# Performance work log

Hardware: AMD Instinct MI355X
Metric: run time of the kernel (lower is better)

Reference implementation:

```python
import math
import jax, jax.numpy as jnp
from jax import lax
import numpy as np

D_MODEL = 1024
BATCH = 4
SEQ = 4096
DEPTH = 2
DEC_BATCH = 8
DEC_SEQ = 64
PAST_LEN = 1024

CHUNK = 64
DA_HEADS = 4
DA_HEAD_DIM = 64
DA_VDIM = 2 * DA_HEAD_DIM
DA_WIDTH = DA_HEADS * DA_VDIM
ML_HEADS = 4
ML_HEAD_DIM = 64
ML_WIDTH = ML_HEADS * ML_HEAD_DIM
ML_CONV = 4
CM_GROUPS = 4
CM_WIDTH = 256
CM_GROUP_DIM = CM_WIDTH // CM_GROUPS
CM_CHUNK = 128
MIX_WIDTH = DA_WIDTH + ML_WIDTH + CM_WIDTH
SPLIT_SIZES = (DA_WIDTH, DA_WIDTH, DA_WIDTH, ML_WIDTH, ML_WIDTH, ML_WIDTH, ML_HEADS, ML_HEADS, CM_WIDTH, CM_WIDTH)
IN_WIDTH = sum(SPLIT_SIZES)
PEER_HEADS = 8
PEER_KEYS = 128
PEER_EXPERTS = PEER_KEYS * PEER_KEYS
PEER_QDIM = 256
PEER_HALF = PEER_QDIM // 2
PEER_TOPK = 16
PEER_BLOCK = 128
REL_BUCKETS = 32
REL_MAX_DIST = 128
QBLOCK = 128
EPS = 1e-6
NEG_INF = -1e30


def rmsnorm(x, g):
    xf = x.astype(jnp.float32)
    y = xf * lax.rsqrt(jnp.mean(xf * xf, axis=-1, keepdims=True) + EPS)
    return (y * g.astype(jnp.float32)).astype(x.dtype)


def split_proj(p):
    offs = [int(o) for o in np.cumsum(SPLIT_SIZES)[:-1]]
    return jnp.split(p, offs, axis=-1)


def rel_bucket(rel):
    half = REL_BUCKETS // 2
    max_exact = half // 2
    ret = jnp.where(rel > 0, half, 0)
    n = jnp.abs(rel)
    nf = jnp.maximum(n, 1).astype(jnp.float32)
    large = max_exact + (jnp.log(nf / max_exact) / math.log(REL_MAX_DIST / max_exact)
                         * (half - max_exact)).astype(jnp.int32)
    large = jnp.minimum(large, half - 1)
    return ret + jnp.where(n < max_exact, n, large)


def rel_bias(q_pos, k_pos, table):
    b = rel_bucket(k_pos[None, :] - q_pos[:, None])
    return jnp.transpose(table[b], (2, 0, 1)).astype(jnp.float32)


def diff_weights(q, k, bias, mask, lam):
    s = jnp.einsum('bqhcd,bkhcd->bhcqk', q, k).astype(jnp.float32) * (DA_HEAD_DIM ** -0.5)
    s = s + bias[None, :, None]
    if mask is not None:
        s = jnp.where(mask, s, NEG_INF)
    p = jax.nn.softmax(s, axis=-1)
    return p[:, :, 0] - lam * p[:, :, 1]


def diff_attention_prompt(q, k, v, rel_table, lam):
    B, S = q.shape[0], q.shape[1]
    nb = S // QBLOCK
    kk = k.reshape(B, S, DA_HEADS, 2, DA_HEAD_DIM)
    k_pos = jnp.arange(S)
    qb = jnp.moveaxis(q.reshape(B, nb, QBLOCK, DA_HEADS, 2, DA_HEAD_DIM), 1, 0)

    def block(args):
        qi, bi = args
        q_pos = bi * QBLOCK + jnp.arange(QBLOCK)
        mask = (k_pos[None, :] // CHUNK) <= (q_pos[:, None] // CHUNK)
        a = diff_weights(qi, kk, rel_bias(q_pos, k_pos, rel_table), mask, lam)
        return jnp.einsum('bhqk,bkhv->bqhv', a.astype(v.dtype), v)

    o = lax.map(block, (qb, jnp.arange(nb)))
    return jnp.moveaxis(o, 0, 1).reshape(B, S, DA_HEADS, DA_VDIM)


def diff_attention_step(q, k_all, v_all, rel_table, lam, past_len):
    B, L = q.shape[0], q.shape[1]
    K = k_all.shape[1]
    kk = k_all.reshape(B, K, DA_HEADS, 2, DA_HEAD_DIM)
    q_pos = past_len + jnp.arange(L)
    k_pos = jnp.arange(K)
    a = diff_weights(q, kk, rel_bias(q_pos, k_pos, rel_table), None, lam)
    return jnp.einsum('bhqk,bkhv->bqhv', a.astype(v_all.dtype), v_all)


def causal_conv(x, prev, w, b):
    L = x.shape[1]
    xp = jnp.concatenate([prev, x], axis=1)
    y = b
    for i in range(ML_CONV):
        y = y + xp[:, i:i + L] * w[i]
    return y, xp[:, xp.shape[1] - (ML_CONV - 1):]


def mlstm_chunk(state, inp):
    C, n, m = state
    q, k, v, ig, lf = inp
    L = q.shape[2]
    F = jnp.cumsum(lf, axis=-1)
    causal = jnp.tril(jnp.ones((L, L), dtype=bool))
    D = jnp.where(causal, F[..., :, None] - F[..., None, :] + ig[..., None, :], NEG_INF)
    inter = F + m[..., None]
    m_t = jnp.maximum(inter, jnp.max(D, axis=-1))
    Sw = jnp.einsum('bhtd,bhsd->bhts', q, k) * jnp.exp(D - m_t[..., None])
    iw = jnp.exp(inter - m_t)
    num = jnp.einsum('bhts,bhsv->bhtv', Sw, v) + iw[..., None] * jnp.einsum('bhtd,bhdv->bhtv', q, C)
    den = jnp.sum(Sw, axis=-1) + iw * jnp.einsum('bhtd,bhd->bht', q, n)
    h = num / jnp.maximum(jnp.abs(den), jnp.exp(-m_t))[..., None]
    FL = F[..., -1]
    tail = FL[..., None] - F + ig
    m_new = jnp.maximum(FL + m, jnp.max(tail, axis=-1))
    wc = jnp.exp(FL + m - m_new)
    ws = jnp.exp(tail - m_new[..., None])
    C_new = wc[..., None, None] * C + jnp.einsum('bhs,bhsd,bhsv->bhdv', ws, k, v)
    n_new = wc[..., None] * n + jnp.einsum('bhs,bhsd->bhd', ws, k)
    return (C_new, n_new, m_new), h


def peer(x2d, w_q, sub_keys, u_tab, v_tab):
    T = x2d.shape[0]
    Tp = ((T + PEER_BLOCK - 1) // PEER_BLOCK) * PEER_BLOCK
    xb = jnp.pad(x2d, ((0, Tp - T), (0, 0))).reshape(Tp // PEER_BLOCK, PEER_BLOCK, D_MODEL)
    keys = sub_keys.astype(jnp.float32)

    def block(xi):
        q = (xi @ w_q).astype(jnp.float32).reshape(PEER_BLOCK, PEER_HEADS, PEER_QDIM)
        q = q * lax.rsqrt(jnp.mean(q * q, axis=-1, keepdims=True) + EPS)
        q = q.reshape(PEER_BLOCK, PEER_HEADS, 2, PEER_HALF)
        s = jnp.einsum('thcd,hckd->thck', q, keys)
        v1, i1 = lax.top_k(s[:, :, 0], PEER_TOPK)
        v2, i2 = lax.top_k(s[:, :, 1], PEER_TOPK)
        cand = (v1[..., :, None] + v2[..., None, :]).reshape(PEER_BLOCK, PEER_HEADS, PEER_TOPK * PEER_TOPK)
        vs, ci = lax.top_k(cand, PEER_TOPK)
        e = (jnp.take_along_axis(i1, ci // PEER_TOPK, axis=-1) * PEER_KEYS
             + jnp.take_along_axis(i2, ci % PEER_TOPK, axis=-1))
        g = jax.nn.softmax(vs, axis=-1)
        act = jax.nn.gelu(jnp.einsum('thkd,td->thk', u_tab[e], xi).astype(jnp.float32), approximate=False)
        return jnp.einsum('thk,thkd->td', (g * act).astype(v_tab.dtype), v_tab[e])

    y = lax.map(block, xb).reshape(Tp, D_MODEL)
    return y[:T]


def layer(x, past, l, rel_table, norm1_g, w_in, da_lambda, da_subln_g, ml_conv_w, ml_conv_b,
          ml_wq, ml_wk, ml_gate_b, ml_norm_g, ml_skip, cm_norm_g, cm_ws, cm_b, w_out,
          norm2_g, peer_wq, peer_keys, peer_u, peer_v):
    B, L = x.shape[0], x.shape[1]
    f32 = jnp.float32
    lam_init = 0.8 - 0.6 * math.exp(-0.3 * l)
    xn = rmsnorm(x, norm1_g)
    qa, ka, va, mc, mv, mo, mi, mf, cu, cv = split_proj(xn @ w_in)

    q = qa.reshape(B, L, DA_HEADS, 2, DA_HEAD_DIM)
    k_rows = ka.reshape(B, L, DA_HEADS, 2 * DA_HEAD_DIM)
    v_rows = va.reshape(B, L, DA_HEADS, DA_VDIM)
    lp = da_lambda.astype(f32)
    lam = jnp.exp(jnp.sum(lp[0] * lp[1])) - jnp.exp(jnp.sum(lp[2] * lp[3])) + lam_init
    if past is None:
        o_da = diff_attention_prompt(q, k_rows, v_rows, rel_table, lam)
    else:
        past_k, past_v = past[0], past[1]
        k_all = jnp.concatenate([past_k, k_rows], axis=1)
        v_all = jnp.concatenate([past_v, v_rows], axis=1)
        o_da = diff_attention_step(q, k_all, v_all, rel_table, lam, past_k.shape[1])
    o_da = (rmsnorm(o_da, da_subln_g) * (1.0 - lam_init)).reshape(B, L, DA_WIDTH)

    prev = jnp.zeros((B, ML_CONV - 1, ML_WIDTH), x.dtype) if past is None else past[5]
    cc, conv_new = causal_conv(mc, prev, ml_conv_w, ml_conv_b)
    cc = jax.nn.silu(cc)
    cch = cc.reshape(B, L, ML_HEADS, ML_HEAD_DIM)
    qm = jnp.einsum('blhd,hde->bhle', cch, ml_wq).astype(f32)
    km = jnp.einsum('blhd,hde->bhle', cch, ml_wk).astype(f32) * (ML_HEAD_DIM ** -0.5)
    vm = jnp.transpose(mv.reshape(B, L, ML_HEADS, ML_HEAD_DIM), (0, 2, 1, 3)).astype(f32)
    ig = jnp.transpose((mi + ml_gate_b[0]).astype(f32), (0, 2, 1))
    lf = jax.nn.log_sigmoid(jnp.transpose((mf + ml_gate_b[1]).astype(f32), (0, 2, 1)))
    if past is None:
        nc = L // CHUNK
        state0 = (jnp.zeros((B, ML_HEADS, ML_HEAD_DIM, ML_HEAD_DIM), f32),
                  jnp.zeros((B, ML_HEADS, ML_HEAD_DIM), f32),
                  jnp.zeros((B, ML_HEADS), f32))

        def to_chunks(t):
            return jnp.moveaxis(t.reshape(t.shape[:2] + (nc, CHUNK) + t.shape[3:]), 2, 0)

        (C_new, n_new, m_new), hs = lax.scan(
            mlstm_chunk, state0,
            (to_chunks(qm), to_chunks(km), to_chunks(vm), to_chunks(ig), to_chunks(lf)))
        h = jnp.moveaxis(hs, 0, 2).reshape(B, ML_HEADS, L, ML_HEAD_DIM)
    else:
        (C_new, n_new, m_new), h = mlstm_chunk(
            (past[2].astype(f32), past[3].astype(f32), past[4].astype(f32)), (qm, km, vm, ig, lf))
    h = jnp.transpose(h, (0, 2, 1, 3))
    hn = rmsnorm(h, ml_norm_g.reshape(ML_HEADS, ML_HEAD_DIM)).reshape(B, L, ML_WIDTH).astype(x.dtype)
    o_ml = (hn + ml_skip * cc) * jax.nn.sigmoid(mo)

    u = jax.nn.gelu(cu, approximate=False)
    vcm = rmsnorm(jax.nn.gelu(cv, approximate=False), cm_norm_g)
    ws = cm_ws * jnp.tril(jnp.ones((CM_CHUNK, CM_CHUNK), cm_ws.dtype))
    vg = vcm.reshape(B, L, CM_GROUPS, CM_GROUP_DIM)
    if past is None:
        nchunk = L // CM_CHUNK
        vgc = vg.reshape(B, nchunk, CM_CHUNK, CM_GROUPS, CM_GROUP_DIM)
        mixed = jnp.einsum('gts,bnsgd->bntgd', ws, vgc) + cm_b.T[None, None, :, :, None]
        mixed = mixed.reshape(B, L, CM_WIDTH)
    else:
        mixed = jnp.einsum('gts,bsgd->btgd', ws[:, :L, :L], vg) + cm_b[:, :L].T[None, :, :, None]
        mixed = mixed.reshape(B, L, CM_WIDTH)
    o_cm = u * mixed

    x = x + jnp.concatenate([o_da, o_ml, o_cm], axis=-1) @ w_out
# ... rest of the reference not shown
```

## Files before the change

kernel.hip:

```cpp
#include <hip/hip_runtime.h>
#include <hip/hip_cooperative_groups.h>
#include <cstdio>
#include <cstdint>

namespace cg = cooperative_groups;

typedef unsigned short bf16_t;
typedef __attribute__((ext_vector_type(8))) __bf16 bf16x8;
typedef __attribute__((ext_vector_type(2))) __bf16 bf16x2;
typedef __attribute__((ext_vector_type(16))) float f32x16;
typedef __attribute__((ext_vector_type(2))) float f32x2;

#define D_MODEL 1024
#define NTOK 16896
#define NPROMPT 16384
#define SEQ 4096
#define NIN 2816
#define EPS 1e-6f
#define LOG2E 1.4426950408889634f
#define SKEYS 1088
#define NCU_UNITS 1056

constexpr size_t O_Y_P = 0;
constexpr size_t O_Y_S = O_Y_P + 16777216;
// ... 627 lines not shown
        int4* dst = reinterpret_cast<int4*>(p.tl() + (((size_t)(mt * 128 + tk) * 16 + nt) * 2 + hl) * 16);
        dst[0] = make_int4(L[0], L[1], L[2], L[3]); dst[1] = make_int4(L[4], L[5], L[6], L[7]);
        dst[2] = make_int4(L[8], L[9], L[10], L[11]); dst[3] = make_int4(L[12], L[13], L[14], L[15]);
      }
      __syncthreads();
    } else if (EPI != EPI_WIN) {
#pragma unroll
      for (int i = 0; i < 2; ++i)
#pragma unroll
        for (int j = 0; j < 2; ++j)
#pragma unroll
          for (int r = 0; r < 16; ++r) {
            int t = mt * 128 + wm * 64 + i * 32 + (r & 3) + 8 * (r >> 2) + 4 * lh;
            int n = nt * 128 + wn * 64 + j * 32 + lr;
            gemm_store<EPI>(p, l, t, n, acc[i][j][r]);
          }
    } else {
      const int seg = nt >> 2;
#pragma unroll
      for (int i = 0; i < 2; ++i)
#pragma unroll
        for (int j = 0; j < 2; ++j) {
          const int n = nt * 128 + wn * 64 + j * 32 + lr;
          if (nt < 4) {
#pragma unroll
            for (int r = 0; r < 16; ++r) {
              int t = mt * 128 + wm * 64 + i * 32 + (r & 3) + 8 * (r >> 2) + 4 * lh;
              p.Qb()[(size_t)t * 512 + n] = f2bf(acc[i][j][r] * (0.125f * LOG2E));
            }
          } else if (nt < 8) {
            const int n2 = n - 512;
#pragma unroll
            for (int r = 0; r < 16; ++r) {
              int t = mt * 128 + wm * 64 + i * 32 + (r & 3) + 8 * (r >> 2) + 4 * lh;
              float v = acc[i][j][r];
              if (t < NPROMPT) {
                p.out[O_K_P + (size_t)l * (4 * 4096 * 512) + (size_t)t * 512 + n2] = v;
                p.Kb()[(size_t)t * 512 + n2] = f2bf(v);
              } else {
                int ts = t - NPROMPT, b = ts >> 6, ii = ts & 63;
                p.out[O_K_S + (size_t)l * (8 * 64 * 512) + (size_t)ts * 512 + n2] = v;
                p.Kbs()[((size_t)(l * 8 + b) * SKEYS + 1024 + ii) * 512 + n2] = f2bf(v);
              }
            }
          } else if (nt < 12) {
            const int n2 = n - 1024, h = n2 >> 7, dv = n2 & 127;
#pragma unroll
            for (int rg = 0; rg < 4; ++rg) {
              int tb = mt * 128 + wm * 64 + i * 32 + 8 * rg + 4 * lh;
              float v0 = acc[i][j][rg * 4 + 0], v1 = acc[i][j][rg * 4 + 1], v2 = acc[i][j][rg * 4 + 2], v3 = acc[i][j][rg * 4 + 3];
              uint2 pk = make_uint2(pack2(v0, v1), pack2(v2, v3));
              int posblk = 2 * lh + (rg & 1);
              if (tb < NPROMPT) {
                float* o = p.out + O_V_P + (size_t)l * (4 * 4096 * 512) + (size_t)tb * 512 + n2;
                o[0] = v0; o[512] = v1; o[1024] = v2; o[1536] = v3;
                int b = tb >> 12, s = tb & 4095;
                int pos = (s & ~15) + posblk * 4;
                *reinterpret_cast<uint2*>(p.Vt() + ((size_t)(b * 4 + h) * 128 + dv) * SEQ + pos) = pk;
              } else {
                int ts = tb - NPROMPT, b = ts >> 6, ii = ts & 63;
                float* o = p.out + O_V_S + (size_t)l * (8 * 64 * 512) + (size_t)ts * 512 + n2;
                o[0] = v0; o[512] = v1; o[1024] = v2; o[1536] = v3;
                int pos = 1024 + (ii & ~15) + posblk * 4;
                *reinterpret_cast<uint2*>(p.Vts() + ((size_t)((l * 8 + b) * 4 + h) * 128 + dv) * SKEYS + pos) = pk;
              }
            }
          } else {
            const int n2 = n - 1536;
            const bool act = (n >= 2304);
#pragma unroll
            for (int r = 0; r < 16; ++r) {
              int t = mt * 128 + wm * 64 + i * 32 + (r & 3) + 8 * (r >> 2) + 4 * lh;
              float v = acc[i][j][r];
              if (act) v = gelu_exact(v);
              p.P5()[(size_t)t * 1280 + n2] = v;
            }
          }
        }
      (void)seg;
    }
  }
}

__device__ __forceinline__ void ph_attn(const Params& p, int l, char* smem, int bid, int nblk) {
  const int tid = tid_opaque(), lane = tid & 63, w = tid >> 6;
  const int c = w >> 1, qhalf = w & 1, lr = lane & 31, lh = lane >> 5;
  float* sLut = reinterpret_cast<float*>(smem + 65536);
  float* sO2 = reinterpret_cast<float*>(smem);
  const float lam = p.lam()[l];
  const float lam_init = 0.8f - 0.6f * expf(-0.3f * (float)l);

  for (int uu = bid; uu < 1056; uu += nblk) {
    int b, h, qc, S, qrow0; const bf16_t *Kbase, *Vbase;
    bool samp = false; int u2 = uu;
    if (uu >= 752 && uu < 784) samp = true; else if (uu >= 784) u2 = uu - 32;
    if (!samp) {
      qc = 63 - (u2 >> 4); int bh = u2 & 15; b = bh >> 2; h = bh & 3; S = SEQ;
      Kbase = p.Kb() + (size_t)b * SEQ * 512 + h * 128;
      Vbase = p.Vt() + (size_t)(b * 4 + h) * 128 * SEQ;
      qrow0 = b * SEQ + qc * 64;
    } else {
      int us = uu - 752; b = us >> 2; h = us & 3; qc = 16; S = SKEYS;
      Kbase = p.Kbs() + (size_t)(l * 8 + b) * SKEYS * 512 + h * 128;
      Vbase = p.Vts() + (size_t)((l * 8 + b) * 4 + h) * 128 * SKEYS;
      qrow0 = NPROMPT + b * 64;
    }
    const int ntiles = qc + 1;
    __syncthreads();
    sLut[tid] = p.lut()[h * 256 + tid];
    if (tid < 128) sLut[256 + tid] = p.da_subln_g()[l * 128 + tid];
    bf16x8 qf[4];
    {
      const bf16_t* qrow = p.Qb() + (size_t)(qrow0 + qhalf * 32 + lr) * 512 + h * 128 + c * 64 + lh * 8;
#pragma unroll
      for (int ks = 0; ks < 4; ++ks) qf[ks] = as_bf16x8(*reinterpret_cast<const uint4*>(qrow + ks * 16));
    }
    f32x16 o[4];
#pragma unroll
    for (int d = 0; d < 4; ++d)
#pragma unroll
      for (int r = 0; r < 16; ++r) o[d][r] = 0.f;
    float m_run = -1e30f, l_run = 0.f;
    const float c15 = p.lut()[h * 256];

    const char* Kt = reinterpret_cast<const char*>(Kbase);
    const char* Vb = reinterpret_cast<const char*>(Vbase);
    const int g_r8 = lane >> 3, g_pc = lane & 7;
#define ATTN_STAGE(KT, BUF)                                                                                         \
  _Pragma("unroll") for (int j = 0; j < 4; ++j) {                                                                   \
    const int I = w * 4 + j;                                                                                        \
    const int rk = (I & 7) * 8 + g_r8;                                                                              \
    const unsigned kof = (unsigned)rk * 1024u + (unsigned)(I >> 3) * 128u + (unsigned)((g_pc ^ ((rk >> 1) & 7)) * 16); \
    __builtin_amdgcn_global_load_lds((const unsigned*)(Kt + (size_t)(KT) * 65536 + kof),                            \
                                     (LAS unsigned*)(smem + (BUF) * 32768 + I * 1024 + lane * 16), 16, 0, 0);       \
    const int rv = I * 8 + g_r8;                                                                                    \
    const unsigned vof = (unsigned)rv * (unsigned)(S * 2) + (unsigned)((g_pc ^ ((rv >> 1) & 7)) * 16);              \
    __builtin_amdgcn_global_load_lds((const unsigned*)(Vb + (size_t)(KT) * 128 + vof),                              \
                                     (LAS unsigned*)(smem + (BUF) * 32768 + 16384 + I * 1024 + lane * 16), 16, 0, 0); \
  }
    ATTN_STAGE(0, 0)
    __syncthreads();
    for (int kt = 0; kt < ntiles; ++kt) {
      const int buf = kt & 1;
      if (kt + 1 < ntiles) { ATTN_STAGE(kt + 1, buf ^ 1) }
      const char* sK = smem + buf * 32768;
      const char* sV = sK + 16384;
      f32x16 s[2];
      {
        bf16x8 kf[2][4];
#pragma unroll
        for (int kb = 0; kb < 2; ++kb)
#pragma unroll
          for (int ks = 0; ks < 4; ++ks) {
            int row = kb * 32 + lr; int pc = (ks * 2 + lh) ^ ((row >> 1) & 7);
            kf[kb][ks] = as_bf16x8(*reinterpret_cast<const uint4*>(sK + c * 8192 + row * 128 + pc * 16));
          }
        __builtin_amdgcn_sched_barrier(0);
#pragma unroll
        for (int kb = 0; kb < 2; ++kb) {
#pragma unroll
          for (int r = 0; r < 16; ++r) s[kb][r] = 0.f;
#pragma unroll
          for (int ks = 0; ks < 4; ++ks) s[kb] = __builtin_amdgcn_mfma_f32_32x32x16_bf16(kf[kb][ks], qf[ks], s[kb], 0, 0, 0);
        }
      }
      bf16x8 vfa[2][4];
#pragma unroll
      for (int k2 = 0; k2 < 2; ++k2)
#pragma unroll
        for (int d = 0; d < 4; ++d) {
          int row = d * 32 + lr; int pc = (k2 * 2 + lh) ^ ((row >> 1) & 7);
          vfa[k2][d] = as_bf16x8(*reinterpret_cast<const uint4*>(sV + row * 128 + pc * 16));
        }
      __builtin_amdgcn_sched_barrier(0);
      float boff = c15;
// ... 12 lines not shown
        for (int r = 0; r < 16; ++r) mx = fmaxf(mx, s[kb][r]);
      mx = swap32_max(mx) + boff;
      if (__any(mx > m_run)) {
        const float m_new = fmaxf(m_run, mx);
        const float alpha = __builtin_amdgcn_exp2f(m_run - m_new);
        m_run = m_new;
        l_run *= alpha;
#pragma unroll
        for (int d = 0; d < 4; ++d)
#pragma unroll
          for (int r = 0; r < 16; ++r) o[d][r] *= alpha;
      }
      const float eoff = boff - m_run;
      float ps = 0.f;
#pragma unroll
      for (int kb = 0; kb < 2; ++kb)
#pragma unroll
        for (int r = 0; r < 16; ++r) { float pv = __builtin_amdgcn_exp2f(s[kb][r] + eoff); s[kb][r] = pv; ps += pv; }
      l_run += ps;
      bf16x8 pf[4];
#pragma unroll
      for (int ks2 = 0; ks2 < 4; ++ks2) {
        const int kb = ks2 >> 1, sh = (ks2 & 1) * 8;
        uint4 pw = make_uint4(pack2(s[kb][sh + 0], s[kb][sh + 1]), pack2(s[kb][sh + 2], s[kb][sh + 3]),
                              pack2(s[kb][sh + 4], s[kb][sh + 5]), pack2(s[kb][sh + 6], s[kb][sh + 7]));
        pf[ks2] = as_bf16x8(pw);
      }
      __builtin_amdgcn_sched_barrier(0);
#define ATTN_VREAD(DST, K2)                                                                        \
  _Pragma("unroll") for (int d = 0; d < 4; ++d) {                                                  \
    int row = d * 32 + lr; int pc = ((K2) * 2 + lh) ^ ((row >> 1) & 7);                            \
    DST[d] = as_bf16x8(*reinterpret_cast<const uint4*>(sV + row * 128 + pc * 16));                 \
  }
#define ATTN_PV(SRC, K2) \
  _Pragma("unroll") for (int d = 0; d < 4; ++d) o[d] = __builtin_amdgcn_mfma_f32_32x32x16_bf16(SRC[d], pf[K2], o[d], 0, 0, 0);
      bf16x8 vfc[4];
      ATTN_VREAD(vfc, 2)
      ATTN_PV(vfa[0], 0)
      __builtin_amdgcn_sched_barrier(0);
      ATTN_VREAD(vfa[0], 3)
      ATTN_PV(vfa[1], 1)
      __builtin_amdgcn_sched_barrier(0);
      ATTN_PV(vfc, 2)
      ATTN_PV(vfa[0], 3)
      __syncthreads();
    }
    int lane_e = lane; asm volatile("" : "+v"(lane_e));
    const int lr_e = lane_e & 31, lh_e = lane_e >> 5;
    float lt = swap32_sum(l_run);
    float inv = 1.f / lt;
    __syncthreads();
    if (c == 1) {
#pragma unroll
      for (int d = 0; d < 4; ++d)
#pragma unroll
        for (int r = 0; r < 16; ++r) sO2[(qhalf * 64 + d * 16 + r) * 64 + lane_e] = o[d][r] * inv;
    }
    __syncthreads();
    if (c == 0) {
      float ss = 0.f;
#pragma unroll
      for (int d = 0; d < 4; ++d)
#pragma unroll
        for (int r = 0; r < 16; ++r) {
          float v = o[d][r] * inv - lam * sO2[(qhalf * 64 + d * 16 + r) * 64 + lane_e];
          o[d][r] = v; ss += v * v;
        }
      ss = swap32_sum(ss);
      const float rn = rsqrtf(ss * (1.f / 128.f) + EPS) * (1.f - lam_init);
      const float* gs = sLut + 256;
      bf16_t* orow = p.xn() + (size_t)(qrow0 + qhalf * 32 + lr_e) * 1024 + h * 128;
#pragma unroll
      for (int d = 0; d < 4; ++d)
#pragma unroll
        for (int rg = 0; rg < 4; ++rg) {
          int dv = d * 32 + 8 * rg + 4 * lh_e;
          float4 g4 = *reinterpret_cast<const float4*>(gs + dv);
          uint2 pk = make_uint2(pack2(o[d][rg * 4 + 0] * rn * g4.x, o[d][rg * 4 + 1] * rn * g4.y),
                                pack2(o[d][rg * 4 + 2] * rn * g4.z, o[d][rg * 4 + 3] * rn * g4.w));
          *reinterpret_cast<uint2*>(orow + dv) = pk;
        }
    }
  }
}


template <int K>
__device__ __forceinline__ void mfma32_f32(f32x16& acc, const float* a, int a_rs, int a_ks, const float* b, int b_ks, int b_js, int lane) {
  const float* ap = a + (lane & 31) * a_rs + (lane >> 5) * a_ks;
  const float* bp = b + (lane >> 5) * b_ks + (lane & 31) * b_js;
#pragma unroll 8
  for (int k = 0; k < K; k += 2) acc = __builtin_amdgcn_mfma_f32_32x32x2f32(ap[k * a_ks], bp[k * b_ks], acc, 0, 0, 0);
}
__device__ __forceinline__ void zero16(f32x16& a) {
#pragma unroll
  for (int r = 0; r < 16; ++r) a[r] = 0.f;
}

__device__ __forceinline__ void ph_mlconv(const Params& p, int l, char* smem, int bid, int nblk) {
  const int tid = tid_opaque();
  float* s_mc = reinterpret_cast<float*>(smem);
  float* s_cc = s_mc + 67 * 64;
  float* s_wq = s_cc + 64 * 65;
  float* s_wk = s_wq + 4096;
  for (int u = bid; u < 264 * 4; u += nblk) {
    const int ci = u >> 2, h = u & 3;
    int token0, bq; bool samp = ci >= 256;
    if (!samp) token0 = ci * 64; else token0 = NPROMPT + (ci - 256) * 64;
    bq = samp ? (ci - 256) : (ci >> 6);
    const int cidx = samp ? 0 : (ci & 63);
    __syncthreads();
    for (int i = tid; i < 67 * 64; i += 256) {
      int r = i >> 6, d = i & 63;
      float v;
      if (r >= 3) v = p.P5()[(size_t)(token0 + r - 3) * 1280 + h * 64 + d];
      else if (samp) v = p.st_conv()[((size_t)(l * 8 + bq) * 3 + r) * 256 + h * 64 + d];
      else if (cidx == 0) v = 0.f;
      else v = p.P5()[(size_t)(token0 + r - 3) * 1280 + h * 64 + d];
      s_mc[i] = v;
    }
    for (int i = tid; i < 4096; i += 256) {
      s_wq[i] = p.ml_wq()[(size_t)(l * 4 + h) * 4096 + i];
      s_wk[i] = p.ml_wk()[(size_t)(l * 4 + h) * 4096 + i];
    }
    __syncthreads();
    {
      const int d = tid & 63, t0 = tid >> 6;
      const int ch = h * 64 + d;
      const float w0 = p.ml_conv_w()[(l * 4 + 0) * 256 + ch], w1 = p.ml_conv_w()[(l * 4 + 1) * 256 + ch];
      const float w2 = p.ml_conv_w()[(l * 4 + 2) * 256 + ch], w3 = p.ml_conv_w()[(l * 4 + 3) * 256 + ch];
      const float bb = p.ml_conv_b()[l * 256 + ch];
      for (int t = t0; t < 64; t += 4) {
        float y = bb + w0 * s_mc[t * 64 + d] + w1 * s_mc[(t + 1) * 64 + d] + w2 * s_mc[(t + 2) * 64 + d] + w3 * s_mc[(t + 3) * 64 + d];
        y = y * sigmoidf_(y);
        s_cc[t * 65 + d] = y;
        p.cc()[(size_t)(token0 + t) * 256 + ch] = y;
      }
      if (samp || cidx == 63) {
        if (tid < 192) {
          int r = tid >> 6;
          float v = s_mc[(64 + r) * 64 + d];
          if (samp) p.out[O_CONV_S + ((size_t)(l * 8 + bq) * 3 + r) * 256 + ch] = v;
          else p.out[O_CONV_P + ((size_t)(l * 4 + bq) * 3 + r) * 256 + ch] = v;
        }
      }
    }
    __syncthreads();
    {
      const int lane = tid & 63, w = tid >> 6, ti = w >> 1, tj = w & 1;
      f32x16 aq, ak; zero16(aq); zero16(ak);
      mfma32_f32<64>(aq, s_cc + ti * 32 * 65, 65, 1, s_wq + tj * 32, 64, 1, lane);
      mfma32_f32<64>(ak, s_cc + ti * 32 * 65, 65, 1, s_wk + tj * 32, 64, 1, lane);
#pragma unroll
      for (int r = 0; r < 16; ++r) {
        const int t = ti * 32 + (r & 3) + 8 * (r >> 2) + 4 * (lane >> 5);
        const size_t o = (size_t)(token0 + t) * 256 + h * 64 + tj * 32 + (lane & 31);
        p.qm()[o] = aq[r];
        p.km()[o] = ak[r] * 0.125f;
      }
      if (w == 0) {
        const int t = token0 + lane;
        const float lfv = p.lf()[(size_t)t * 4 + h], igv = p.ig()[(size_t)t * 4 + h];
        float F = lfv;
#pragma unroll
        for (int d = 1; d < 64; d <<= 1) { float n = __shfl_up(F, d); if (lane >= d) F += n; }
        const float FL = __shfl(F, 63);
        const float mx = wave_max(FL - F + igv);
        p.Fc()[(size_t)t * 4 + h] = F;
        if (lane == 0) {
          const int cu = samp ? 1024 + bq * 4 + h : (bq * 4 + h) * 64 + cidx;
          p.FLs()[cu] = FL; p.mxt()[cu] = mx;
        }
      }
    }
  }
}

__device__ __forceinline__ void cu_decode(int cu, int& token0, int& h) {
  if (cu < 1024) { int bh = cu >> 6, c = cu & 63; token0 = (bh >> 2) * SEQ + c * 64; h = bh & 3; }
  else { int us = cu - 1024; token0 = NPROMPT + (us >> 2) * 64; h = us & 3; }
}

__device__ __forceinline__ void ph_mlU(const Params& p, int l, char* smem, int bid, int nblk) {
  const int tid = tid_opaque();
  const int lane = tid & 63, w = tid >> 6, ti = w >> 1, tj = w & 1;
  float* s_k = reinterpret_cast<float*>(smem);
  float* s_v = s_k + 4096;
  for (int cu = bid; cu < NCU_UNITS; cu += nblk) {
    int token0, h; cu_decode(cu, token0, h);
    float m0, mn, FL;
    {
      const bool samp = cu >= 1024;
      const int cu0 = samp ? cu : (cu & ~63), c = samp ? 0 : (cu & 63);
      float flv = 0.f, mxv = 0.f;
      if (lane <= c) { flv = p.FLs()[cu0 + lane]; mxv = p.mxt()[cu0 + lane]; }
      float m = samp ? p.st_m()[l * 32 + (cu - 1024)] : 0.f;
      for (int j = 0; j < c; ++j) {
        const float fj = __int_as_float(__builtin_amdgcn_readlane(__float_as_int(flv), j));
        const float xj = __int_as_float(__builtin_amdgcn_readlane(__float_as_int(mxv), j));
        m = fmaxf(fj + m, xj);
      }
      FL = __int_as_float(__builtin_amdgcn_readlane(__float_as_int(flv), c));
      const float xc = __int_as_float(__builtin_amdgcn_readlane(__float_as_int(mxv), c));
      m0 = m; mn = fmaxf(FL + m, xc);
      if (tid == 0) {
        p.mst()[cu] = m0; p.mnx()[cu] = mn; p.wcs()[cu] = expf(FL + m0 - mn);
        if (samp) p.out[O_M_S + l * 32 + (cu - 1024)] = mn;
        else if (c == 63) p.out[O_M_P + l * 16 + (cu >> 6)] = mn;
      }
    }
    __syncthreads();
    for (int i = tid; i < 1024; i += 256) {
      int s = i >> 4, d4 = (i & 15) * 4;
      const int t = token0 + s;
      float wsv = expf(FL - p.Fc()[(size_t)t * 4 + h] + p.ig()[(size_t)t * 4 + h] - mn);
      float4 k4 = *reinterpret_cast<const float4*>(p.km() + (size_t)t * 256 + h * 64 + d4);
      float4 v4 = *reinterpret_cast<const float4*>(p.P5() + (size_t)t * 1280 + 256 + h * 64 + d4);
      *reinterpret_cast<float4*>(s_k + s * 64 + d4) = make_float4(k4.x * wsv, k4.y * wsv, k4.z * wsv, k4.w * wsv);
      *reinterpret_cast<float4*>(s_v + s * 64 + d4) = v4;
    }
    __syncthreads();
    f32x16 acc; zero16(acc);
    mfma32_f32<64>(acc, s_k + ti * 32, 1, 64, s_v + tj * 32, 64, 1, lane);
#pragma unroll
    for (int r = 0; r < 16; ++r) {
      const int d = ti * 32 + (r & 3) + 8 * (r >> 2) + 4 * (lane >> 5);
      p.U()[(size_t)cu * 4096 + d * 64 + tj * 32 + (lane & 31)] = acc[r];
    }
    if (tid < 64) {
      float s0 = 0.f;
      for (int s = 0; s < 64; ++s) s0 += s_k[s * 64 + tid];
      p.un()[(size_t)cu * 64 + tid] = s0;
    }
  }
}

__device__ __forceinline__ void ph_mlscan(const Params& p, int l, int bid, int nblk) {
  const size_t gtid = (size_t)bid * 256 + tid_opaque(), gsz = (size_t)nblk * 256;
  const size_t NPC = 16 * 4096, NSC = 32 * 4096, NPN = 16 * 64, NSN = 32 * 64;
  for (size_t i = gtid; i < NPC + NSC + NPN + NSN; i += gsz) {
    if (i < NPC) {
      int bh = (int)(i >> 12), e = (int)(i & 4095);
      float C = 0.f;
      for (int c = 0; c < 64; ++c) {
        int cu = bh * 64 + c;
        p.Cst()[(size_t)cu * 4096 + e] = C;
        C = p.wcs()[cu] * C + p.U()[(size_t)cu * 4096 + e];
      }
      p.out[O_C_P + (size_t)l * (16 * 4096) + i] = C;
    } else if (i < NPC + NSC) {
      size_t j = i - NPC; int us = (int)(j >> 12), e = (int)(j & 4095); int cu = 1024 + us;
      float C = p.st_c()[(size_t)l * (32 * 4096) + j];
      p.Cst()[(size_t)cu * 4096 + e] = C;
      p.out[O_C_S + (size_t)l * (32 * 4096) + j] = p.wcs()[cu] * C + p.U()[(size_t)cu * 4096 + e];
    } else if (i < NPC + NSC + NPN) {
      size_t j = i - NPC - NSC; int bh = (int)(j >> 6), d = (int)(j & 63);
      float n = 0.f;
      for (int c = 0; c < 64; ++c) {
// ... 31 lines not shown
      int s = i >> 4, d4 = (i & 15) * 4;
      const int t = token0 + s;
      float4 q4 = *reinterpret_cast<const float4*>(p.qm() + (size_t)t * 256 + h * 64 + d4);
      float4 k4 = *reinterpret_cast<const float4*>(p.km() + (size_t)t * 256 + h * 64 + d4);
      float4 v4 = *reinterpret_cast<const float4*>(p.P5() + (size_t)t * 1280 + 256 + h * 64 + d4);
      float4 c4 = *reinterpret_cast<const float4*>(p.Cst() + (size_t)cu * 4096 + s * 64 + d4);
      s_q[s * 65 + d4] = q4.x; s_q[s * 65 + d4 + 1] = q4.y; s_q[s * 65 + d4 + 2] = q4.z; s_q[s * 65 + d4 + 3] = q4.w;
      s_k[s * 65 + d4] = k4.x; s_k[s * 65 + d4 + 1] = k4.y; s_k[s * 65 + d4 + 2] = k4.z; s_k[s * 65 + d4 + 3] = k4.w;
      *reinterpret_cast<float4*>(s_v + s * 64 + d4) = v4;
      *reinterpret_cast<float4*>(s_C + s * 64 + d4) = c4;
    }
    if (tid < 64) {
      const int t = token0 + tid;
      float F = p.Fc()[(size_t)t * 4 + h], g = p.ig()[(size_t)t * 4 + h];
      s_F[tid] = F; s_a[tid] = g - F;
      s_n[tid] = p.nst()[(size_t)cu * 64 + tid];
    }
    __syncthreads();
    if (tid < 64) {
      float pm = -1e30f;
      for (int s = 0; s <= tid; ++s) pm = fmaxf(pm, s_a[s]);
      float F = s_F[tid];
      float mt = F + fmaxf(m0, pm);
      s_mt[tid] = mt;
      s_iw[tid] = expf(F + m0 - mt);
    }
    __syncthreads();
    const int lane = tid & 63, w = tid >> 6, ti = w >> 1, tj = w & 1;
    const int ty = tid >> 4, tx = tid & 15;
    {
      f32x16 accS; zero16(accS);
      mfma32_f32<64>(accS, s_q + ti * 32 * 65, 65, 1, s_k + tj * 32 * 65, 1, 65, lane);
      __syncthreads();
      const int s = tj * 32 + (lane & 31);
      const float as = s_a[s];
#pragma unroll
      for (int r = 0; r < 16; ++r) {
        const int t = ti * 32 + (r & 3) + 8 * (r >> 2) + 4 * (lane >> 5);
        s_k[t * 65 + s] = (s <= t) ? accS[r] * expf(s_F[t] + as - s_mt[t]) : 0.f;
      }
    }
    __syncthreads();
    if (tid < 64) {
      float den = 0.f, qn = 0.f;
      for (int s = 0; s < 64; ++s) { den += s_k[tid * 65 + s]; qn += s_q[tid * 65 + s] * s_n[s]; }
      s_den[tid] = den + s_iw[tid] * qn;
    }
    {
      f32x16 accN, accC; zero16(accN); zero16(accC);
      mfma32_f32<64>(accN, s_k + ti * 32 * 65, 65, 1, s_v + tj * 32, 64, 1, lane);
      mfma32_f32<64>(accC, s_q + ti * 32 * 65, 65, 1, s_C + tj * 32, 64, 1, lane);
      __syncthreads();
#pragma unroll
      for (int r = 0; r < 16; ++r) {
        const int t = ti * 32 + (r & 3) + 8 * (r >> 2) + 4 * (lane >> 5);
        s_q[t * 65 + tj * 32 + (lane & 31)] = accN[r] + s_iw[t] * accC[r];
      }
    }
    __syncthreads();
#pragma unroll
    for (int i = 0; i < 4; ++i) {
      const int t = ty * 4 + i;
      const float dn = fmaxf(fabsf(s_den[t]), expf(-s_mt[t]));
      float hv[4]; float ss = 0.f;
#pragma unroll
      for (int j = 0; j < 4; ++j) { hv[j] = s_q[t * 65 + tx * 4 + j] / dn; ss += hv[j] * hv[j]; }
      ss = row16_sum(ss);
      const float rn = rsqrtf(ss * (1.f / 64.f) + EPS);
      const int ch = h * 64 + tx * 4;
      const size_t tg = (size_t)(token0 + t);
      float4 g4 = *reinterpret_cast<const float4*>(p.ml_norm_g() + l * 256 + ch);
      float4 k4 = *reinterpret_cast<const float4*>(p.ml_skip() + l * 256 + ch);
      float4 c4 = *reinterpret_cast<const float4*>(p.cc() + tg * 256 + ch);
      float4 o4 = *reinterpret_cast<const float4*>(p.P5() + tg * 1280 + 512 + ch);
      float r0 = (hv[0] * rn * g4.x + k4.x * c4.x) * sigmoidf_(o4.x);
      float r1 = (hv[1] * rn * g4.y + k4.y * c4.y) * sigmoidf_(o4.y);
      float r2 = (hv[2] * rn * g4.z + k4.z * c4.z) * sigmoidf_(o4.z);
      float r3 = (hv[3] * rn * g4.w + k4.w * c4.w) * sigmoidf_(o4.w);
      *reinterpret_cast<uint2*>(p.xn() + tg * 1024 + 512 + ch) = make_uint2(pack2(r0, r1), pack2(r2, r3));
    }
  }
}

__device__ __forceinline__ void ph_cmlp(const Params& p, int l, char* smem, int bid, int nblk) {
  const int tid = tid_opaque(), lane = tid & 63, w = tid >> 6;
  float* s_vg = reinterpret_cast<float*>(smem);
  float* s_ws = s_vg + 128 * 64;
  float* s_r = s_ws + 128 * 33;
  for (int u = bid; u < 544; u += nblk) {
    const int g = u & 3, ci = u >> 2;
    const bool samp = ci >= 128;
    const int L = samp ? 64 : 128;
    const int token0 = samp ? NPROMPT + (ci - 128) * 64 : ci * 128;
    __syncthreads();
    for (int r = w; r < L; r += 4) {
      float4 v = *reinterpret_cast<const float4*>(p.P5() + (size_t)(token0 + r) * 1280 + 1024 + lane * 4);
      float ss = v.x * v.x + v.y * v.y + v.z * v.z + v.w * v.w;
      ss = wave_sum(ss);
      if (lane == 0) s_r[r] = rsqrtf(ss * (1.f / 256.f) + EPS);
    }
    __syncthreads();
    for (int i = tid; i < L * 16; i += 256) {
      int s = i >> 4, d4 = (i & 15) * 4;
      float4 v = *reinterpret_cast<const float4*>(p.P5() + (size_t)(token0 + s) * 1280 + 1024 + g * 64 + d4);
      float4 gn = *reinterpret_cast<const float4*>(p.cm_norm_g() + l * 256 + g * 64 + d4);
      float r = s_r[s];
      float4 o = make_float4(v.x * r * gn.x, v.y * r * gn.y, v.z * r * gn.z, v.w * r * gn.w);
      *reinterpret_cast<float4*>(s_vg + s * 64 + d4) = o;
      if (samp) {
        int ts = token0 - NPROMPT + s;
        *reinterpret_cast<float4*>(p.out + O_CMV_S + (size_t)l * (512 * 256) + (size_t)ts * 256 + g * 64 + d4) = o;
      }
    }
    const int rtA = (w < 2) ? 3 : 2, rtB = (w < 2) ? 0 : 1, ct = w & 1;
    const int nrt = L >> 5;
    f32x16 accA, accB; zero16(accA); zero16(accB);
    const float* wsg = p.cm_ws() + (size_t)(l * 4 + g) * 128 * 128;
    for (int s0 = 0; s0 < L; s0 += 32) {
      __syncthreads();
      for (int i = tid; i < L * 32; i += 256) {
        int t = i >> 5, ss = i & 31;
        s_ws[t * 33 + ss] = (s0 + ss <= t) ? wsg[t * 128 + s0 + ss] : 0.f;
      }
      __syncthreads();
      const int c = s0 >> 5;
      if (rtA < nrt && c <= rtA) mfma32_f32<32>(accA, s_ws + rtA * 32 * 33, 33, 1, s_vg + s0 * 64 + ct * 32, 64, 1, lane);
      if (rtB < nrt && c <= rtB) mfma32_f32<32>(accB, s_ws + rtB * 32 * 33, 33, 1, s_vg + s0 * 64 + ct * 32, 64, 1, lane);
    }
    __syncthreads();
#pragma unroll
    for (int r = 0; r < 16; ++r) {
      const int tr = (r & 3) + 8 * (r >> 2) + 4 * (lane >> 5);
      if (rtA < nrt) s_vg[(rtA * 32 + tr) * 64 + ct * 32 + (lane & 31)] = accA[r];
      if (rtB < nrt) s_vg[(rtB * 32 + tr) * 64 + ct * 32 + (lane & 31)] = accB[r];
    }
    __syncthreads();
    {
      const int ty = tid >> 4, tx = tid & 15;
      if (ty * 8 < L) {
#pragma unroll
        for (int i = 0; i < 8; ++i) {
          const int t = ty * 8 + i;
          const float bb = p.cm_b()[(l * 4 + g) * 128 + t];
          const size_t tg = (size_t)(token0 + t);
          float4 a4 = *reinterpret_cast<const float4*>(s_vg + t * 64 + tx * 4);
          float4 u4 = *reinterpret_cast<const float4*>(p.P5() + tg * 1280 + 768 + g * 64 + tx * 4);
          *reinterpret_cast<uint2*>(p.xn() + tg * 1024 + 768 + g * 64 + tx * 4) =
              make_uint2(pack2(u4.x * (a4.x + bb), u4.y * (a4.y + bb)), pack2(u4.z * (a4.z + bb), u4.w * (a4.w + bb)));
        }
      }
    }
  }
}

__device__ __forceinline__ void ph_topk(const Params& p, int l, char* smem, int bid, int nblk) {
  const int tid = tid_opaque(), lane = tid & 63, w = tid >> 6;
  float* s_tile = reinterpret_cast<float*>(smem) + w * (64 * 33);
  int* s_list = reinterpret_cast<int*>(smem + 4 * 64 * 33 * 4) + w * (2 * 16 * 64);
  float* s_ss = reinterpret_cast<float*>(smem + 4 * 64 * 33 * 4 + 4 * 2 * 16 * 64 * 4) + w * 64;
  for (int u = bid * 4 + w; u < 264 * 8; u += nblk * 4) {
    const int tg = u >> 3, h = u & 7;
    const int t0 = tg * 64;
    {
      const float4 pp = *reinterpret_cast<const float4*>(p.ssp() + (size_t)(t0 + lane) * 32 + h * 4);
      s_ss[lane] = pp.x + pp.y + pp.z + pp.w;
    }
    int L1[16], L2[16];
#pragma unroll
    for (int j = 0; j < 16; ++j) { L1[j] = (int)0x80000000; L2[j] = (int)0x80000000; }
#pragma unroll
    for (int c = 0; c < 2; ++c) {
      const int4* la = reinterpret_cast<const int4*>(p.tl() + (((size_t)(t0 + lane) * 16 + h * 2 + c) * 2) * 16);
// ... 446 lines not shown
#define XB_TMO      128
#define XB_XCNT(j)  (256  + 64 * (j))
#define XB_XSUB(j)  (1280 + 64 * (j))
#define XB_XGEN(j)  (2304 + 64 * (j))
#define XB_TOP      3328
#define XB_TOPGEN   3392
#define XCD_BAR_WORDS 3456
#define XB_SPIN_CAP (1u << 22)
__device__ __forceinline__ unsigned xb_ld(unsigned* p)              { return __hip_atomic_load(p, __ATOMIC_RELAXED, __HIP_MEMORY_SCOPE_AGENT); }
__device__ __forceinline__ unsigned xb_add(unsigned* p, unsigned v) { return __hip_atomic_fetch_add(p, v, __ATOMIC_RELAXED, __HIP_MEMORY_SCOPE_AGENT); }
__device__ __forceinline__ unsigned xb_xcc_id() { return (unsigned)__builtin_amdgcn_s_getreg((3 << 11) | 20) & 0xFu; }
#define XB_SPIN(cond, bar) do { unsigned _sp = 0; while (cond) { __builtin_amdgcn_s_sleep(1); \
    if ((++_sp & 255u) == 0u) { if (xb_ld(&(bar)[XB_TMO])) break; if (_sp > XB_SPIN_CAP) { atomicAdd(&(bar)[XB_TMO], 1u); break; } } } } while (0)

struct XcdBarrier { unsigned* bar; unsigned x; volatile LAS unsigned* st; };

__device__ __forceinline__ XcdBarrier xcd_barrier_post(unsigned* bar, volatile LAS unsigned* st) {
  XcdBarrier b; b.bar = bar; b.x = xb_xcc_id(); b.st = st;
  if (threadIdx.x == 0) (void)xb_add(&bar[XB_XCNT(b.x)], 1u);
  return b;
}
__device__ __forceinline__ void xcd_barrier_complete(unsigned* bar, unsigned x, unsigned& nloc, unsigned& nx) {
  const unsigned G = gridDim.x * gridDim.y * gridDim.z;
  unsigned sum, cnt, mine, sp = 0u;
  for (;;) {
    sum = 0u; cnt = 0u; mine = 0u;
#pragma unroll
    for (unsigned j = 0; j < 16; ++j) { const unsigned c = xb_ld(&bar[XB_XCNT(j)]); sum += c; cnt += (c > 0u) ? 1u : 0u; mine = (j == x) ? c : mine; }
    if (sum == G) break;
    __builtin_amdgcn_s_sleep(1);
    if ((++sp & 255u) == 0u) { if (xb_ld(&bar[XB_TMO])) break; if (sp > XB_SPIN_CAP) { atomicAdd(&bar[XB_TMO], 1u); break; } }
  }
  nloc = mine > 0u ? mine : 1u; nx = cnt > 0u ? cnt : 1u;
}
__device__ __forceinline__ void xcd_barrier(const XcdBarrier& b) {
  asm volatile("s_waitcnt vmcnt(0)" ::: "memory");
  __syncthreads();
  if (threadIdx.x == 0) {
    unsigned* bar = b.bar;
    __builtin_amdgcn_s_waitcnt(0);
    unsigned nloc = b.st[0], nx = b.st[1];
    if (nloc == 0u) { xcd_barrier_complete(bar, b.x, nloc, nx); b.st[0] = nloc; b.st[1] = nx; }
    const unsigned old = xb_add(&bar[XB_XSUB(b.x)], 1u);
    const unsigned gen = old / nloc;
    if (old + 1u == (gen + 1u) * nloc) {
      __builtin_amdgcn_fence(__ATOMIC_RELEASE, "agent");
      asm volatile("s_waitcnt vmcnt(0)" ::: "memory");
      const unsigned og = xb_add(&bar[XB_TOP], 1u);
      const unsigned tg = og / nx;
      if (og + 1u == (tg + 1u) * nx) xb_add(&bar[XB_TOPGEN], 1u);
      else XB_SPIN(xb_ld(&bar[XB_TOPGEN]) == tg, bar);
      __builtin_amdgcn_fence(__ATOMIC_ACQUIRE, "agent");
      xb_add(&bar[XB_XGEN(b.x)], 1u);
      asm volatile("s_waitcnt vmcnt(0)" ::: "memory");
    } else {
      XB_SPIN(xb_ld(&bar[XB_XGEN(b.x)]) == gen, bar);
      __builtin_amdgcn_fence(__ATOMIC_ACQUIRE, "agent");
      asm volatile("s_waitcnt vmcnt(0)" ::: "memory");
    }
  }
  __syncthreads();
}

#define GSYNC() xcd_barrier(xb)
#define PP(wi) phase_params(p, wi)
#define BN bid_opaque(bid), nblk_opaque(nblk)

template <int L>
__device__ __forceinline__ void layer_phases(const Params& p, char* smem, const XcdBarrier& xb, int bid, int nblk) {
  if (L == 0) {
  ph_rmsnorm<0>(PP(false), L, BN);
#if PROBE == 11
  GSYNC();
  ph_rmsnorm<0>(PP(false), L, BN);
#endif
  GSYNC();
  }
  ph_gemm<EPI_WIN>(PP(false), L, smem, BN);
#if PROBE == 1
  GSYNC();
  ph_gemm<EPI_WIN>(PP(false), L, smem, BN);
#endif
  GSYNC();
  ph_attn(PP(false), L, smem, BN);
#if PROBE == 4
  GSYNC();
  ph_attn(PP(false), L, smem, BN);
#endif
  ph_mlconv(PP(false), L, smem, BN);
#if PROBE == 8 || PROBE == 20
  GSYNC();
  ph_mlconv(PP(false), L, smem, BN);
#endif
  ph_cmlp(PP(false), L, smem, BN);
#if PROBE == 7 || PROBE == 20
  GSYNC();
  ph_cmlp(PP(false), L, smem, BN);
#endif
  GSYNC();
  ph_mlU(PP(false), L, smem, BN);
#if PROBE == 9 || PROBE == 20
  GSYNC();
  ph_mlU(PP(false), L, smem, BN);
#endif
  GSYNC();
  ph_mlscan(PP(false), L, BN);
#if PROBE == 10 || PROBE == 20
  GSYNC();
  ph_mlscan(PP(false), L, BN);
#endif
  GSYNC();
  ph_mlout(PP(false), L, smem, BN);
#if PROBE == 6 || PROBE == 20
  GSYNC();
  ph_mlout(PP(false), L, smem, BN);
#endif
  GSYNC();
  ph_gemm<EPI_WOUT>(PP(false), L, smem, BN);
  GSYNC();
  ph_rmsnorm<1>(PP(false), L, BN);
  GSYNC();
  ph_gemm<EPI_PQ>(PP(false), L, smem, BN);
#if PROBE == 2
  GSYNC();
  ph_gemm<EPI_PQ>(PP(false), L, smem, BN);
#endif
  GSYNC();
  ph_topk(PP(false), L, smem, BN);
#if PROBE == 5
  GSYNC();
  ph_topk(PP(false), L, smem, BN);
#endif
  GSYNC();
  ph_gather2<(L == 1)>(PP(false), L, smem, BN);
  GSYNC();
}

__global__ void __launch_bounds__(256, 2) mega_kernel(Params p) {
  __shared__ __attribute__((aligned(16))) char smem[SMEM_BYTES];
  __shared__ uint4 xb_words;
  cg::grid_group grid = cg::this_grid();
  const int bid = blockIdx.x, nblk = gridDim.x;
  if (threadIdx.x == 0) xb_words = make_uint4(0u, 0u, 0u, 0u);
  __syncthreads();
  XcdBarrier xb = xcd_barrier_post(reinterpret_cast<unsigned*>(p.ws), (volatile LAS unsigned*)&xb_words);
  grid.sync();
  ph_prep(PP(true), smem, BN);
#if PROBE == 12
  GSYNC();
  ph_prep(PP(true), smem, BN);
#endif
  GSYNC();
  layer_phases<0>(p, smem, xb, bid, nblk);
  layer_phases<1>(p, smem, xb, bid, nblk);
}

static inline size_t align_up(size_t v, size_t a) { return (v + a - 1) / a * a; }

extern "C" void kernel_launch(void* const* d_in, const int* in_sizes, int n_in, void* d_out, int out_size, void* d_ws,
                              size_t ws_size, hipStream_t stream) {
  Params p{};
  for (int i = 0; i < 30; ++i) p.in[i] = reinterpret_cast<const float*>(d_in[i]);
  p.out = reinterpret_cast<float*>(d_out);
  p.ws = reinterpret_cast<char*>(d_ws);
  if (WS_NEED > ws_size) { fprintf(stderr, "workspace too small: need %zu have %zu\n", (size_t)WS_NEED, ws_size); return; }
  static int grid_blocks = 0;
  if (!grid_blocks) {
    int dev = 0, cus = 0, per_cu = 0;
    hipGetDevice(&dev);
    hipDeviceGetAttribute(&cus, hipDeviceAttributeMultiprocessorCount, dev);
    hipOccupancyMaxActiveBlocksPerMultiprocessor(&per_cu, mega_kernel, 256, 0);
    if (per_cu > 2) per_cu = 2;
    if (per_cu < 1) per_cu = 1;
    grid_blocks = cus * per_cu;
  }
  hipMemsetAsync(d_ws, 0, 16384, stream);
  void* args[] = {&p};
  hipError_t e = hipLaunchCooperativeKernel((void*)mega_kernel, dim3(grid_blocks), dim3(256), args, 0, stream);
  if (e != hipSuccess) fprintf(stderr, "cooperative launch failed: %s (grid %d)\n", hipGetErrorString(e), grid_blocks);
}
```

Before: 2.970 ms.

## Replace static strided scheduling of attn/mlconv/cmlp with a shared atomic work queue

The three barrier-free phases (attention, mLSTM conv, chunk MLP) were distributed statically by block index. They are now drained from one global atomic counter, so blocks that finish early pull the next item across phase boundaries. The goal is better load balance, since attention items have very uneven cost (causal chunk index). The cost is an atomic plus two block syncs per item, and the counter must be zeroed beforehand and not reused across calls; any reset of the counters is not visible here.

```diff
diff --git a/kernel.hip b/kernel.hip
--- a/kernel.hip
+++ b/kernel.hip
@@ -733,7 +733,15 @@
   }
 }
 
-__device__ __forceinline__ void ph_attn(const Params& p, int l, char* smem, int bid, int nblk) {
+struct WorkQ { unsigned* cnt; volatile int* slot; };
+__device__ __forceinline__ int wq_next(const WorkQ& q) {
+  __syncthreads();
+  if (threadIdx.x == 0) *q.slot = (int)__hip_atomic_fetch_add(q.cnt, 1u, __ATOMIC_RELAXED, __HIP_MEMORY_SCOPE_AGENT);
+  __syncthreads();
+  return __builtin_amdgcn_readfirstlane(*q.slot);
+}
+
+__device__ __forceinline__ int ph_attn(const Params& p, int l, char* smem, const WorkQ& wq) {
   const int tid = tid_opaque(), lane = tid & 63, w = tid >> 6;
   const int c = w >> 1, qhalf = w & 1, lr = lane & 31, lh = lane >> 5;
   float* sLut = reinterpret_cast<float*>(smem + 65536);
@@ -741,7 +749,8 @@
   const float lam = p.lam()[l];
   const float lam_init = 0.8f - 0.6f * expf(-0.3f * (float)l);
 
-  for (int uu = bid; uu < 1056; uu += nblk) {
+  int uu;
+  for (uu = wq_next(wq); uu < 1056; uu = wq_next(wq)) {
     int b, h, qc, S, qrow0; const bf16_t *Kbase, *Vbase;
     bool samp = false; int u2 = uu;
     if (uu >= 752 && uu < 784) samp = true; else if (uu >= 784) u2 = uu - 32;
@@ -920,8 +929,8 @@
         }
     }
   }
-}
-
+  return uu;
+}
 
 template <int K>
 __device__ __forceinline__ void mfma32_f32(f32x16& acc, const float* a, int a_rs, int a_ks, const float* b, int b_ks, int b_js, int lane) {
@@ -935,13 +944,14 @@
   for (int r = 0; r < 16; ++r) a[r] = 0.f;
 }
 
-__device__ __forceinline__ void ph_mlconv(const Params& p, int l, char* smem, int bid, int nblk) {
+__device__ __forceinline__ int ph_mlconv(const Params& p, int l, char* smem, const WorkQ& wq, int item) {
   const int tid = tid_opaque();
   float* s_mc = reinterpret_cast<float*>(smem);
   float* s_cc = s_mc + 67 * 64;
   float* s_wq = s_cc + 64 * 65;
   float* s_wk = s_wq + 4096;
-  for (int u = bid; u < 264 * 4; u += nblk) {
+  for (; item < 1056 + 264 * 4; item = wq_next(wq)) {
+    const int u = item - 1056;
     const int ci = u >> 2, h = u & 3;
     int token0, bq; bool samp = ci >= 256;
     if (!samp) token0 = ci * 64; else token0 = NPROMPT + (ci - 256) * 64;
@@ -1012,6 +1022,7 @@
       }
     }
   }
+  return item;
 }
 
 __device__ __forceinline__ void cu_decode(int cu, int& token0, int& h) {
@@ -1209,12 +1220,13 @@
   }
 }
 
-__device__ __forceinline__ void ph_cmlp(const Params& p, int l, char* smem, int bid, int nblk) {
+__device__ __forceinline__ void ph_cmlp(const Params& p, int l, char* smem, const WorkQ& wq, int item) {
   const int tid = tid_opaque(), lane = tid & 63, w = tid >> 6;
   float* s_vg = reinterpret_cast<float*>(smem);
   float* s_ws = s_vg + 128 * 64;
   float* s_r = s_ws + 128 * 33;
-  for (int u = bid; u < 544; u += nblk) {
+  for (; item < 1056 + 264 * 4 + 544; item = wq_next(wq)) {
+    const int u = item - (1056 + 264 * 4);
     const int g = u & 3, ci = u >> 2;
     const bool samp = ci >= 128;
     const int L = samp ? 64 : 128;
@@ -1827,21 +1839,13 @@
   ph_gemm<EPI_WIN>(PP(false), L, smem, BN);
 #endif
   GSYNC();
-  ph_attn(PP(false), L, smem, BN);
-#if PROBE == 4
-  GSYNC();
-  ph_attn(PP(false), L, smem, BN);
-#endif
-  ph_mlconv(PP(false), L, smem, BN);
-#if PROBE == 8 || PROBE == 20
-  GSYNC();
-  ph_mlconv(PP(false), L, smem, BN);
-#endif
-  ph_cmlp(PP(false), L, smem, BN);
-#if PROBE == 7 || PROBE == 20
-  GSYNC();
-  ph_cmlp(PP(false), L, smem, BN);
-#endif
+  {
+    const Params q = PP(false);
+    WorkQ wq; wq.cnt = reinterpret_cast<unsigned*>(q.ws) + 8 + L; wq.slot = reinterpret_cast<volatile int*>(smem + SMEM_BYTES - 8);
+    int item = ph_attn(q, L, smem, wq);
+    item = ph_mlconv(PP(false), L, smem, wq, item);
+    ph_cmlp(PP(false), L, smem, wq, item);
+  }
   GSYNC();
   ph_mlU(PP(false), L, smem, BN);
 #if PROBE == 9 || PROBE == 20
```

After: 2.908 ms. -2.1%, faster.
